# Kernel optimization log

Measured on AMD Instinct MI355X. Metric: run time of the kernel, lower is better.

The kernel has to match this reference:

```python
"""Hybrid chunk-causal encoder trunk: DEPTH layers, each with parallel head groups (Hymba-style).

Each layer:
  h = RMSNorm(x)
  one combined input projection h @ w_in -> columns partitioned into
    group A (chunked gMLP spatial gating, 4 groups x 128 ch): u, v
    group B (differential attention, 4 heads): q (2 x 64 per head), k (2 x 64), v (128)
  A: u*(W_s RMSNorm(v) + b), W_s is 128x128 per group, block-lower-triangular at CHUNK granularity
  B: (softmax(q1 k1^T) - lambda softmax(q2 k2^T)) v, QK-norm, NoPE, chunk-causal mask, 128-query blocks
  per-group output RMSNorm, concat over groups, one output projection, residual add
  h = RMSNorm(x); gated MLP with causal depthwise conv (width 3) on the gate branch; residual add

Inputs: x (BATCH, SEQ, D_MODEL) float32 plus per-layer parameters stacked on a leading DEPTH axis.
Output: (BATCH, SEQ, D_MODEL).
"""
import math
import jax, jax.numpy as jnp
from jax import lax

D_MODEL = 1024
BATCH = 16
SEQ = 2048
DEPTH = 4

CHUNK = 64
MIX_WIDTH = D_MODEL
A_WIDTH = MIX_WIDTH // 2
B_WIDTH = MIX_WIDTH - A_WIDTH
A_HEADS = 4
A_HEAD_DIM = A_WIDTH // A_HEADS
SPATIAL_CHUNK = 128
DIFF_HEADS = 4
DIFF_HEAD_DIM = B_WIDTH // (2 * DIFF_HEADS)
Q_BLOCK = 128
D_FF = 2816
CONV_WIDTH = 3
EPS = 1e-6
IN_WIDTH = 2 * A_WIDTH + 3 * B_WIDTH


def rms_norm(x, w):
    xf = x.astype(jnp.float32)
    y = xf * lax.rsqrt(jnp.mean(xf * xf, axis=-1, keepdims=True) + EPS)
    return (y * w.astype(jnp.float32)).astype(x.dtype)


def chunk_causal_mask(q_pos, k_pos):
    return (k_pos[None, :] // CHUNK) <= (q_pos[:, None] // CHUNK)


def spatial_gating_unit(u, v, v_norm_w, w_s, b_s):
    bsz, seq, heads, dh = v.shape
    v = rms_norm(v, v_norm_w)
    n_chunks = seq // SPATIAL_CHUNK
    pos = jnp.arange(SPATIAL_CHUNK)
    mask = chunk_causal_mask(pos, pos)
    w = jnp.where(mask[None], w_s, jnp.zeros_like(w_s)).astype(v.dtype)
    vc = v.reshape(bsz, n_chunks, SPATIAL_CHUNK, heads, dh)
    mixed = jnp.einsum('hij,bnjhd->bnihd', w, vc) + b_s.T.astype(v.dtype)[None, None, :, :, None]
    return u * mixed.reshape(bsz, seq, heads, dh)


def diff_attention(q, k, v, lam):
    seq = q.shape[1]
    scale = DIFF_HEAD_DIM ** -0.5
    outs = []
    for qb in range(seq // Q_BLOCK):
        start, end = qb * Q_BLOCK, (qb + 1) * Q_BLOCK
        q_blk = q[:, start:end].astype(jnp.float32)
        k_blk = k[:, :end].astype(jnp.float32)
        s = jnp.einsum('bihcd,bjhcd->bhcij', q_blk, k_blk) * scale
        mask = chunk_causal_mask(jnp.arange(start, end), jnp.arange(end))
        s = jnp.where(mask, s, -jnp.inf)
        p = jax.nn.softmax(s, axis=-1)
        a = p[:, :, 0] - lam * p[:, :, 1]
        outs.append(jnp.einsum('bhij,bjhe->bihe', a, v[:, :end].astype(jnp.float32)))
    return jnp.concatenate(outs, axis=1).astype(v.dtype)


def causal_depthwise_conv(g, w, b):
    seq = g.shape[1]
    gp = jnp.pad(g, ((0, 0), (CONV_WIDTH - 1, 0), (0, 0)))
    out = b.astype(g.dtype)
    for tap in range(CONV_WIDTH):
        out = out + w[tap].astype(g.dtype) * gp[:, tap:tap + seq]
    return out


def hybrid_layer(x, layer_idx, norm_attn_w, w_in, gmlp_v_norm_w, spatial_w, spatial_b,
                 gmlp_out_norm_w, q_norm_w, k_norm_w, lambda_q1, lambda_k1, lambda_q2,
                 lambda_k2, diff_out_norm_w, w_out, norm_ffn_w, w_gate, w_up, conv_w,
                 conv_b, w_down):
    bsz, seq, _ = x.shape
    h = rms_norm(x, norm_attn_w)
    proj = h @ w_in
    splits = [A_WIDTH, 2 * A_WIDTH, 2 * A_WIDTH + B_WIDTH, 2 * A_WIDTH + 2 * B_WIDTH]
    a_u, a_v, b_q, b_k, b_v = jnp.split(proj, splits, axis=-1)

    a_u = jax.nn.gelu(a_u, approximate=False).reshape(bsz, seq, A_HEADS, A_HEAD_DIM)
    a_v = jax.nn.gelu(a_v, approximate=False).reshape(bsz, seq, A_HEADS, A_HEAD_DIM)
    a_out = spatial_gating_unit(a_u, a_v, gmlp_v_norm_w, spatial_w, spatial_b)
    a_out = rms_norm(a_out, gmlp_out_norm_w).reshape(bsz, seq, A_WIDTH)

    q = rms_norm(b_q.reshape(bsz, seq, DIFF_HEADS, 2, DIFF_HEAD_DIM), q_norm_w)
    k = rms_norm(b_k.reshape(bsz, seq, DIFF_HEADS, 2, DIFF_HEAD_DIM), k_norm_w)
    v = b_v.reshape(bsz, seq, DIFF_HEADS, 2 * DIFF_HEAD_DIM)
    lambda_init = 0.8 - 0.6 * math.exp(-0.3 * (layer_idx + 1))
    lam = (jnp.exp(jnp.sum(lambda_q1.astype(jnp.float32) * lambda_k1.astype(jnp.float32)))
           - jnp.exp(jnp.sum(lambda_q2.astype(jnp.float32) * lambda_k2.astype(jnp.float32)))
           + lambda_init)
    o = diff_attention(q, k, v, lam)
    b_out = (rms_norm(o, diff_out_norm_w) * (1.0 - lambda_init)).reshape(bsz, seq, B_WIDTH)

    x = x + jnp.concatenate([a_out, b_out], axis=-1) @ w_out

    h = rms_norm(x, norm_ffn_w)
    g = causal_depthwise_conv(h @ w_gate, conv_w, conv_b)
    f = jax.nn.silu(g) * (h @ w_up)
    return x + f @ w_down


def setup_inputs(seed: int = 0) -> dict:
    key = jax.random.key(seed)
    ks = jax.random.split(key, 20)
    f32 = jnp.float32
    L = DEPTH
    res_scale = (2 * DEPTH) ** -0.5

    def nrm(k, shape, scale):
        return jax.random.normal(k, shape, f32) * scale

    return {
        "x": nrm(ks[0], (BATCH, SEQ, D_MODEL), 1.0),
        "norm_attn_w": 1.0 + nrm(ks[1], (L, D_MODEL), 0.02),
        "w_in": nrm(ks[2], (L, D_MODEL, IN_WIDTH), D_MODEL ** -0.5),
        "gmlp_v_norm_w": 1.0 + nrm(ks[3], (L, A_HEADS, A_HEAD_DIM), 0.02),
        "spatial_w": nrm(ks[4], (L, A_HEADS, SPATIAL_CHUNK, SPATIAL_CHUNK), SPATIAL_CHUNK ** -0.5),
        "spatial_b": 1.0 + nrm(ks[5], (L, A_HEADS, SPATIAL_CHUNK), 0.02),
        "gmlp_out_norm_w": 1.0 + nrm(ks[6], (L, A_HEADS, A_HEAD_DIM), 0.02),
        "q_norm_w": 1.0 + nrm(ks[7], (L, DIFF_HEAD_DIM), 0.02),
        "k_norm_w": 1.0 + nrm(ks[8], (L, DIFF_HEAD_DIM), 0.02),
        "lambda_q1": nrm(ks[9], (L, DIFF_HEAD_DIM), 0.1),
        "lambda_k1": nrm(ks[10], (L, DIFF_HEAD_DIM), 0.1),
        "lambda_q2": nrm(ks[11], (L, DIFF_HEAD_DIM), 0.1),
        "lambda_k2": nrm(ks[12], (L, DIFF_HEAD_DIM), 0.1),
        "diff_out_norm_w": 1.0 + nrm(ks[13], (L, 2 * DIFF_HEAD_DIM), 0.02),
        "w_out": nrm(ks[14], (L, MIX_WIDTH, D_MODEL), MIX_WIDTH ** -0.5 * res_scale),
        "norm_ffn_w": 1.0 + nrm(ks[15], (L, D_MODEL), 0.02),
        "w_gate": nrm(ks[16], (L, D_MODEL, D_FF), D_MODEL ** -0.5),
        "w_up": nrm(ks[17], (L, D_MODEL, D_FF), D_MODEL ** -0.5),
        "conv_w": nrm(ks[18], (L, CONV_WIDTH, D_FF), CONV_WIDTH ** -0.5),
        "conv_b": nrm(jax.random.fold_in(ks[18], 1), (L, D_FF), 0.02),
        "w_down": nrm(ks[19], (L, D_FF, D_MODEL), D_FF ** -0.5 * res_scale),
    }


def reference(x, norm_attn_w, w_in, gmlp_v_norm_w, spatial_w, spatial_b, gmlp_out_norm_w,
              q_norm_w, k_norm_w, lambda_q1, lambda_k1, lambda_q2, lambda_k2,
              diff_out_norm_w, w_out, norm_ffn_w, w_gate, w_up, conv_w, conv_b, w_down):
    for layer in range(DEPTH):
        x = hybrid_layer(
            x, layer, norm_attn_w[layer], w_in[layer], gmlp_v_norm_w[layer], spatial_w[layer],
            spatial_b[layer], gmlp_out_norm_w[layer], q_norm_w[layer], k_norm_w[layer],
            lambda_q1[layer], lambda_k1[layer], lambda_q2[layer], lambda_k2[layer],
            diff_out_norm_w[layer], w_out[layer], norm_ffn_w[layer], w_gate[layer], w_up[layer],
            conv_w[layer], conv_b[layer], w_down[layer])
    return x
```

## Files before the change

kernel.hip:

```cpp
#include <hip/hip_runtime.h>
#include <hip/hip_cooperative_groups.h>
#include <cstdio>
#include <cmath>
#include <cstring>

typedef unsigned short bf16_t;
#define DI __device__ __forceinline__

constexpr int T_TOK = 32768, DM = 1024, SEQ = 2048, DFF = 2816, INW = 2560, NLAYER = 4;
constexpr float EPS = 1e-6f;
constexpr float QSCALE = 0.125f * 1.4426950408889634f;

constexpr size_t MiB = 1024ull * 1024ull;
constexpr size_t OFF_XB = 0;
constexpr size_t OFF_R = 64 * MiB;
constexpr size_t OFF_U = OFF_R, OFF_Q = OFF_R + 32 * MiB, OFF_KB = OFF_R + 64 * MiB, OFF_GVT = OFF_R + 96 * MiB, OFF_VT = OFF_R + 128 * MiB, OFF_MIX = OFF_R + 160 * MiB;
constexpr size_t OFF_F = OFF_R, OFF_GB = OFF_R + 176 * MiB, OFF_PB = OFF_R + 188 * MiB, OFF_UB = OFF_R + 200 * MiB;
constexpr size_t OFF_W = 288 * MiB, W_STRIDE = 24 * MiB;
constexpr size_t WO_IN = 0, WO_OUT = 5 * MiB, WO_GU = 7 * MiB, WO_DN = 18 * MiB, WO_SP = 23 * MiB + 512 * 1024;
constexpr size_t OFF_SS1 = 384 * MiB, OFF_SS2 = OFF_SS1 + 256 * 1024, OFF_SSV = OFF_SS2 + 256 * 1024;
constexpr size_t OFF_BAR = 385 * MiB + 512 * 1024;
constexpr size_t OFF_TMP1 = 386 * MiB, OFF_TMP2 = 418 * MiB;

DI int tid_opaque() { int t = threadIdx.x; asm volatile("" : "+v"(t)); return t; }
// ... 229 lines not shown
      s = wave_sum(s); if (lane == 0) SS1[row] = f2fx(s); } }
  { u64* SSV = (u64*)(ws + OFF_SSV); for (int i = gtid; i < T_TOK * 4; i += gsz) SSV[i] = 0ull; }
  { const int lane = tidp & 63, wv = tidp >> 6, n4 = lane & 15, kq = lane >> 4; LAS unsigned char* wl = lds + wv * 9216;
    for (int t = blockIdx.x * 8 + wv; t < NLAYER * 3008; t += gridDim.x * 8) {
      const int l = t / 3008; int r = t - l * 3008; const LP lp = make_lp(p, l);
      const float* src; const float* ks; bf16_t* dst; int ld, K, rt, kt, col;
      if (r < 640) { rt = r % 40; kt = r / 40; dst = (bf16_t*)lp.WinT; K = 1024; ld = INW; ks = lp.norm_attn_w; src = lp.w_in; const int row = 64 * rt + 4 * n4;
        if (row < 1536) { const int L = (row & ~255) + perm_logical(row & 255); col = L < 512 ? L : L + 512; } else { const int q = row - 1536; col = q < 512 ? 512 + q : 1536 + q; } }
      else if (r < 896) { r -= 640; rt = r & 15; kt = r >> 4; dst = (bf16_t*)lp.WoutT; K = 1024; ld = DM; ks = nullptr; src = lp.w_out; col = perm_res(64 * rt + 4 * n4); }
      else if (r < 2304) { r -= 896; rt = r % 88; kt = r / 88; dst = (bf16_t*)lp.WguT; K = 1024; ld = DFF; ks = lp.norm_ffn_w; const int row = 64 * rt + 4 * n4, pn = row >> 8, pp = row & 255;
        src = (pp >> 7) ? lp.w_up : lp.w_gate; const int q = pp & 127; col = 128 * pn + 32 * ((q >> 5) & 3) + 8 * ((q >> 2) & 3) + 4 * ((q >> 4) & 1) + (q & 3); }
      else { r -= 2304; rt = r & 15; kt = r >> 4; dst = (bf16_t*)lp.WdT; K = DFF; ld = DM; ks = nullptr; src = lp.w_down; col = perm_res(64 * rt + 4 * n4); }
      const float* sp = src + (size_t)(64 * kt + 16 * kq) * ld + col;
      f32x4 v[16];
#pragma unroll
      for (int j = 0; j < 16; ++j) v[j] = *(const f32x4*)(sp + (size_t)j * ld);
      if (ks) {
#pragma unroll
        for (int i = 0; i < 4; ++i) { const f32x4 sc = *(const f32x4*)(ks + 64 * kt + 16 * kq + 4 * i); v[4 * i] *= sc[0]; v[4 * i + 1] *= sc[1]; v[4 * i + 2] *= sc[2]; v[4 * i + 3] *= sc[3]; } }
#pragma unroll
      for (int n = 0; n < 4; ++n)
#pragma unroll
        for (int hh = 0; hh < 2; ++hh) { u32x4_t w; w.x = pk2(v[8 * hh][n], v[8 * hh + 1][n]); w.y = pk2(v[8 * hh + 2][n], v[8 * hh + 3][n]); w.z = pk2(v[8 * hh + 4][n], v[8 * hh + 5][n]); w.w = pk2(v[8 * hh + 6][n], v[8 * hh + 7][n]);
          *(LAS u32x4_t*)(wl + (4 * n4 + n) * 144 + (16 * kq + 8 * hh) * 2) = w; }
#pragma unroll
      for (int i = 0; i < 8; ++i) { const int row = 8 * i + (lane >> 3), pc = lane & 7; const u32x4_t w = *(const LAS u32x4_t*)(wl + row * 144 + pc * 16);
        *(u32x4_t*)(dst + (size_t)(64 * rt + row) * K + 64 * kt + pc * 8) = w; }
    }
  }
  for (int l = 0; l < NLAYER; ++l) { const LP lp = make_lp(p, l);
    for (int i = gtid; i < 65536; i += gsz) { const int jj = i & 127, ii = (i >> 7) & 127; ((bf16_t*)lp.Wsp)[i] = ((jj >> 6) <= (ii >> 6)) ? f2bf(lp.sp_w[i]) : (bf16_t)0; } }
}

struct DupOrder : pg8::StaticOrder {
  __device__ bool next(int i, Unit& u) const { return pg8::StaticOrder::next(i >> 1, u); }
};
struct EpiResid {
  static constexpr bool PERM = false, AFTER_DRAIN = false, TWICE = (PROBE_EPI_ACE != 0);
  const float* base32; float* out32; bf16_t* XB; u64* SS;
  DI void operator()(const f32x4 (&acc)[2][2][4][2], const Unit& u, int wr, int wc, int fr, int fq) const {
    const int row0 = u.pm * 256 + wr * 64 + fr, col0 = u.pn * 256 + wc * 32 + 8 * fq;
    if (base32) {
      f32x4 nb[2][2];
#pragma unroll
      for (int bj = 0; bj < 2; ++bj)
#pragma unroll
        for (int n = 0; n < 2; ++n) nb[bj][n] = *(const f32x4*)(base32 + (size_t)row0 * DM + col0 + bj * 128 + n * 4);
#pragma unroll
      for (int g = 0; g < 8; ++g) { const int ai = g >> 2, m = g & 3; const int row = row0 + ai * 128 + m * 16; const size_t ro = (size_t)row * DM + col0; float ss = 0.f;
        f32x4 cbv[2][2];
#pragma unroll
        for (int bj = 0; bj < 2; ++bj)
#pragma unroll
          for (int n = 0; n < 2; ++n) cbv[bj][n] = nb[bj][n];
        if (g < 7) { const int r2 = row0 + ((g + 1) >> 2) * 128 + ((g + 1) & 3) * 16;
#pragma unroll
          for (int bj = 0; bj < 2; ++bj)
#pragma unroll
            for (int n = 0; n < 2; ++n) nb[bj][n] = *(const f32x4*)(base32 + (size_t)r2 * DM + col0 + bj * 128 + n * 4); }
#pragma unroll
        for (int bj = 0; bj < 2; ++bj) { const f32x4 v0 = acc[ai][bj][m][0] + cbv[bj][0], v1 = acc[ai][bj][m][1] + cbv[bj][1];
          u32x4_t w; w.x = pk2(v0[0], v0[1]); w.y = pk2(v0[2], v0[3]); w.z = pk2(v1[0], v1[1]); w.w = pk2(v1[2], v1[3]); *(u32x4_t*)(XB + ro + bj * 128) = w;
          ss += ((v0[0] * v0[0] + v0[1] * v0[1]) + (v0[2] * v0[2] + v0[3] * v0[3])) + ((v1[0] * v1[0] + v1[1] * v1[1]) + (v1[2] * v1[2] + v1[3] * v1[3])); }
        ss += __shfl_xor(ss, 16); ss += __shfl_xor(ss, 32); if (fq == 0) fx_add(SS + row, ss);
        asm volatile("" ::: "memory"); }
    } else {
// ... 28 lines not shown
#pragma unroll
    for (int g = 0; g < 8; ++g) rsv[g] = SS1[row0 + (g >> 2) * 128 + (g & 3) * 16];
    if (region == 0) {
#pragma unroll
      for (int g = 0; g < 8; ++g) { const int ai = g >> 2, m = g & 3; const int row = row0 + ai * 128 + m * 16; const float rs = rs1024(rsv[g]);
#pragma unroll
        for (int bj = 0; bj < 2; ++bj) { const f32x4 a = acc[ai][bj][m][0] * rs, b = acc[ai][bj][m][1] * rs; u32x4_t w;
          w.x = pk2(gelu1(a[0]), gelu1(a[1])); w.y = pk2(gelu1(a[2]), gelu1(a[3])); w.z = pk2(gelu1(b[0]), gelu1(b[1])); w.w = pk2(gelu1(b[2]), gelu1(b[3]));
          *(u32x4_t*)(U + (size_t)row * 512 + u.pn * 256 + lc0 + 32 * bj) = w; } }
    } else {
      const bool isq = region == 1; const float* wp = (isq ? qw : kw) + 8 * fq; bf16_t* dst = (isq ? Q : KB) + (u.pn & 1) * 256 + lc0; const float sc = isq ? QSCALE : 1.0f;
      f32x4 wv[2][2];
#pragma unroll
      for (int bj = 0; bj < 2; ++bj)
#pragma unroll
        for (int n = 0; n < 2; ++n) wv[bj][n] = *(const f32x4*)(wp + 32 * bj + 4 * n);
#pragma unroll
      for (int g = 0; g < 8; ++g) { const int ai = g >> 2, m = g & 3; const int row = row0 + ai * 128 + m * 16; const float rs = rs1024(rsv[g]); float ss = 0.f; f32x4 v[2][2];
#pragma unroll
        for (int bj = 0; bj < 2; ++bj)
#pragma unroll
          for (int n = 0; n < 2; ++n) { v[bj][n] = acc[ai][bj][m][n] * rs; const f32x4 t = v[bj][n]; ss += (t[0] * t[0] + t[1] * t[1]) + (t[2] * t[2] + t[3] * t[3]); }
        ss += __shfl_xor(ss, 16); ss += __shfl_xor(ss, 32);
        const float r2 = rsqrtf(ss * (1.0f / 64.0f) + EPS) * sc;
#pragma unroll
        for (int bj = 0; bj < 2; ++bj) { const f32x4 a = v[bj][0] * r2 * wv[bj][0], b = v[bj][1] * r2 * wv[bj][1]; u32x4_t w;
          w.x = pk2(a[0], a[1]); w.y = pk2(a[2], a[3]); w.z = pk2(b[0], b[1]); w.w = pk2(b[2], b[3]);
          *(u32x4_t*)(dst + (size_t)row * 512 + 32 * bj) = w; } }
    }
  }
};
struct EpiA2 {
  static constexpr bool PERM = false, AFTER_DRAIN = false, TWICE = (PROBE_EPI_ACE != 0);
  const u64* SS1; bf16_t *GVT, *VT; u64* SSV;
  DI void operator()(const f32x4 (&acc)[2][2][4][2], const Unit& u, int wr, int wc, int fr, int fq) const {
    const int colbase = u.pn * 256 + wc * 32;
    f32x4 rs[2][2];
#pragma unroll
    for (int bj = 0; bj < 2; ++bj)
#pragma unroll
      for (int n = 0; n < 2; ++n) { const u64* sp = SS1 + colbase + bj * 128 + n * 16 + 4 * fq; rs[bj][n] = (f32x4){rs1024(sp[0]), rs1024(sp[1]), rs1024(sp[2]), rs1024(sp[3])}; }
    if (u.pm < 2) {
#pragma unroll
      for (int ai = 0; ai < 2; ++ai) { const int head = 2 * u.pm + ai;
#pragma unroll
        for (int bj = 0; bj < 2; ++bj)
#pragma unroll
          for (int n = 0; n < 2; ++n) { f32x4 sq = (f32x4){0.f, 0.f, 0.f, 0.f}; const int tok = colbase + bj * 128 + n * 16 + 4 * fq;
#pragma unroll
            for (int m = 0; m < 4; ++m) { const int row = u.pm * 256 + ai * 128 + wr * 64 + m * 16 + fr;
              const f32x4 a = acc[ai][bj][m][n] * rs[bj][n]; f32x4 g; g[0] = gelu1(a[0]); g[1] = gelu1(a[1]); g[2] = gelu1(a[2]); g[3] = gelu1(a[3]);
              u32x2_t w; w.x = pk2(g[0], g[1]); w.y = pk2(g[2], g[3]); *(u32x2_t*)(GVT + (size_t)row * T_TOK + tok) = w; sq += g * g; }
#pragma unroll
            for (int e = 0; e < 4; ++e) sq[e] = row_sum16(sq[e]);
            if (fr == 0) {
#pragma unroll
              for (int e = 0; e < 4; ++e) fx_add(SSV + (size_t)(tok + e) * 4 + head, sq[e]); }
            asm volatile("" ::: "memory"); } }
    } else {
#pragma unroll
      for (int ai = 0; ai < 2; ++ai)
#pragma unroll
        for (int m = 0; m < 4; ++m) { const int row = (u.pm - 2) * 256 + ai * 128 + wr * 64 + m * 16 + fr;
#pragma unroll
          for (int bj = 0; bj < 2; ++bj)
#pragma unroll
            for (int n = 0; n < 2; ++n) { const f32x4 a = acc[ai][bj][m][n] * rs[bj][n]; u32x2_t w; w.x = pk2(a[0], a[1]); w.y = pk2(a[2], a[3]);
              *(u32x2_t*)(VT + (size_t)row * T_TOK + colbase + bj * 128 + n * 16 + 8 * (fq & 1) + 4 * (fq >> 1)) = w; } }
    }
  }
};
struct EpiD {
  static constexpr bool PERM = false, AFTER_DRAIN = false, TWICE = (PROBE_EPI_D != 0);
  const u64* SS2; const float *cw, *cb; bf16_t* F; float *GB, *PB, *UB;
  DI void operator()(const f32x4 (&acc)[2][2][4][2], const Unit& u, int wr, int wc, int fr, int fq) const {
    const int cbase = u.pn * 128 + wc * 32 + 8 * fq;
    const int rb0 = u.pm * 256 + wr * 64;
    u64 rsv[8]; f32x4 w0[2], w1[2], w2[2], bb[2];
#pragma unroll
    for (int g = 0; g < 8; ++g) rsv[g] = SS2[rb0 + (g >> 2) * 128 + (g & 3) * 16 + fr];
#pragma unroll
    for (int n = 0; n < 2; ++n) { w0[n] = *(const f32x4*)(cw + cbase + 4 * n); w1[n] = *(const f32x4*)(cw + DFF + cbase + 4 * n); w2[n] = *(const f32x4*)(cw + 2 * DFF + cbase + 4 * n); bb[n] = *(const f32x4*)(cb + cbase + 4 * n); }
#pragma unroll
    for (int ai = 0; ai < 2; ++ai) {
      const int rb = rb0 + ai * 128, bd = rb >> 6;
      float rs[4];
#pragma unroll
      for (int m = 0; m < 4; ++m) rs[m] = rs1024(rsv[ai * 4 + m]);
      unsigned fo[4][4];
#pragma unroll
      for (int n = 0; n < 2; ++n) {
        const int cn = cbase + 4 * n;
        f32x4 pg, ug, gg; float fv[4][4];
#pragma unroll
        for (int e = 0; e < 4; ++e) {
          float G[4], r1[4], r2[4];
#pragma unroll
          for (int m = 0; m < 4; ++m) { G[m] = acc[ai][0][m][n][e] * rs[m]; r1[m] = dpp_ror1(G[m]); r2[m] = dpp_ror2(G[m]); }
#pragma unroll
          for (int m = 0; m < 4; ++m) {
            const float p1 = (fr >= 1) ? r1[m] : (m > 0 ? r1[m > 0 ? m - 1 : 0] : 0.f);
            const float p2 = (fr >= 2) ? r2[m] : (m > 0 ? r2[m > 0 ? m - 1 : 0] : 0.f);
            const float g = w2[n][e] * G[m] + w1[n][e] * p1 + w0[n][e] * p2 + bb[n][e];
            const float uv = acc[ai][1][m][n][e] * rs[m];
            if (m == 0) { pg[e] = g; ug[e] = uv; }
            if (m == 3) gg[e] = G[3];
            fv[m][e] = g * __builtin_amdgcn_rcpf(1.0f + __expf(-g)) * uv;
          }
        }
#pragma unroll
        for (int m = 0; m < 4; ++m) { fo[m][2 * n] = pk2(fv[m][0], fv[m][1]); fo[m][2 * n + 1] = pk2(fv[m][2], fv[m][3]); }
        if (fr < 2) { *(f32x4*)(PB + (size_t)(bd * 2 + fr) * DFF + cn) = pg; *(f32x4*)(UB + (size_t)(bd * 2 + fr) * DFF + cn) = ug; }
        if (fr >= 14) { *(f32x4*)(GB + (size_t)(bd * 2 + fr - 14) * DFF + cn) = gg; }
      }
#pragma unroll
      for (int m = 0; m < 4; ++m) {
        if (!(m == 0 && fr < 2)) { u32x4_t w; w.x = fo[m][0]; w.y = fo[m][1]; w.z = fo[m][2]; w.w = fo[m][3]; *(u32x4_t*)(F + (size_t)(rb + 16 * m + fr) * DFF + cbase) = w; }
      }
    }
  }
};
DI void fixup_phase(const LP& lp, unsigned char* ws, int vcu, int loc) {
  const float *GB = (const float*)(ws + OFF_GB), *PB = (const float*)(ws + OFF_PB), *UB = (const float*)(ws + OFF_UB); bf16_t* F = (bf16_t*)(ws + OFF_F);
  const int t_ = tid_opaque(); const int w0 = loc ? (vcu >> 5) * 90112 + (vcu & 31) * 512 + t_ : blockIdx.x * 512 + t_, wend = loc ? ((vcu >> 5) + 1) * 90112 : 512 * 2 * 704, gsz = loc ? 32 * 512 : gridDim.x * 512;
  for (int w = w0; w < wend; w += gsz) {
    const int c = (w % 704) * 4, j = (w / 704) & 1, bd = w / 1408;
    f32x4 g = *(const f32x4*)(PB + (size_t)(bd * 2 + j) * DFF + c);
    if (bd & 31) { const f32x4 gm1 = *(const f32x4*)(GB + (size_t)((bd - 1) * 2 + 1) * DFF + c); const f32x4 w0 = *(const f32x4*)(lp.conv_w + c);
      if (j == 0) { const f32x4 gm2 = *(const f32x4*)(GB + (size_t)((bd - 1) * 2) * DFF + c); const f32x4 w1 = *(const f32x4*)(lp.conv_w + DFF + c); g += w1 * gm1 + w0 * gm2; }
      else g += w0 * gm1; }
    const f32x4 uv = *(const f32x4*)(UB + (size_t)(bd * 2 + j) * DFF + c); float f[4];
#pragma unroll
    for (int e = 0; e < 4; ++e) f[e] = g[e] * __builtin_amdgcn_rcpf(1.0f + __expf(-g[e])) * uv[e];
    u32x2_t o; o.x = pk2(f[0], f[1]); o.y = pk2(f[2], f[3]);
    *(u32x2_t*)(F + (size_t)(bd * 64 + j) * DFF + c) = o;
  }
}

DI void spatial_phase(const LP& lp, unsigned char* ws, LAS unsigned char* lds, int vcu, int loc) {
  const bf16_t *U = (const bf16_t*)(ws + OFF_U), *GVT = (const bf16_t*)(ws + OFF_GVT); const u64* SSV = (const u64*)(ws + OFF_SSV); bf16_t* MIX = (bf16_t*)(ws + OFF_MIX);
  constexpr int TB = 32768;
  LAS float* sr = (LAS float*)(lds + 2 * TB);
  const int tid = tid_opaque(), lane = tid & 63, w = __builtin_amdgcn_readfirstlane(tid >> 6), l15 = lane & 15, kq = lane >> 4;
#define SP_STAGE(item, buf) do { const int h_ = (item) & 3, t_ = ((item) >> 2) * 128; _Pragma("unroll") for (int i = 0; i < 4; ++i) { const int P = (w * 4 + i) * 64 + lane, row = P >> 4, pc = (P & 15) ^ (row & 15); \
    __builtin_amdgcn_global_load_lds((const unsigned*)(GVT + (size_t)(h_ * 128 + row) * T_TOK + t_ + pc * 8), (LAS unsigned*)(lds + (buf) * TB + (w * 4 + i) * 1024), 16, 0, 0); } } while (0)
  LAS float* vn_l = sr + 128; LAS float* on_l = vn_l + 512; LAS float* sb_l = on_l + 512;
  const int it_step = loc ? 1 : (int)gridDim.x, it_end = loc ? vcu * 4 + 4 : 1024;
  int it = loc ? vcu * 4 : (int)blockIdx.x, buf = 0;
  if (it < it_end) SP_STAGE(it, 0);
  { const float a = lp.v_norm_w[tid], b = lp.out_norm_w[tid], c = lp.sp_b[tid]; vn_l[tid] = a; on_l[tid] = b; sb_l[tid] = c; }
  asm volatile("s_waitcnt vmcnt(0)" ::: "memory");
  __syncthreads();
  const int x_lane = l15 * 256 + ((kq ^ l15) << 4);
  const int i0 = 16 * w, nks = (w < 4) ? 2 : 4;
  u32x4_t rawN[4]; u32x2_t urN[8]; u64 ssvN = 0ull;
#define SP_LOADREGS(item) do { const int h_ = (item) & 3, t_ = ((item) >> 2) * 128; \
    _Pragma("unroll") for (int ks = 0; ks < 4; ++ks) rawN[ks] = (ks < nks) ? *(const u32x4_t*)(lp.Wsp + (size_t)(h_ * 128 + i0 + l15) * 128 + ks * 32 + kq * 8) : (u32x4_t){0u, 0u, 0u, 0u}; \
    _Pragma("unroll") for (int dt = 0; dt < 8; ++dt) urN[dt] = *(const u32x2_t*)(U + (size_t)(t_ + i0 + l15) * 512 + h_ * 128 + 16 * dt + 4 * kq); \
    ssvN = (tid < 128) ? SSV[(size_t)(t_ + tid) * 4 + h_] : 0ull; } while (0)
  if (it < it_end) SP_LOADREGS(it);
  for (; it < it_end; it += it_step, buf ^= 1) {
    const int h = it & 3, tok0 = (it >> 2) * 128, irow = tok0 + i0 + l15;
    u32x4_t raw[4]; u32x2_t ur[8];
#pragma unroll
    for (int ks = 0; ks < 4; ++ks) raw[ks] = rawN[ks];
#pragma unroll
    for (int dt = 0; dt < 8; ++dt) ur[dt] = urN[dt];
    const u64 ssv = ssvN;
    const float bias = sb_l[h * 128 + i0 + l15];
    const int nit = it + it_step;
    if (nit < it_end) { SP_STAGE(nit, buf ^ 1); SP_LOADREGS(nit); }
    if (tid < 128) sr[tid] = rsqrtf(fx2f(ssv) * (1.0f / 128.0f) + EPS);
    __syncthreads();
    bf16x8 yf[4];
#pragma unroll
    for (int ks = 0; ks < 4; ++ks) { const LAS float* sp = sr + ks * 32 + kq * 8; const u32x4_t r = raw[ks]; u32x4_t o;
      o.x = pk2(bflo(r.x) * sp[0], bfhi(r.x) * sp[1]); o.y = pk2(bflo(r.y) * sp[2], bfhi(r.y) * sp[3]); o.z = pk2(bflo(r.z) * sp[4], bfhi(r.z) * sp[5]); o.w = pk2(bflo(r.w) * sp[6], bfhi(r.w) * sp[7]);
      yf[ks] = __builtin_bit_cast(bf16x8, o); }
    const LAS unsigned char* tb = lds + buf * TB;
    float o[8][4]; float ss = 0.f;
#pragma unroll
    for (int dt = 0; dt < 8; ++dt) {
      f32x4 acc = (f32x4){0.f, 0.f, 0.f, 0.f};
#pragma unroll
      for (int ks = 0; ks < 4; ++ks) if (ks < nks) {
        const bf16x8 xf = *(const LAS bf16x8*)(tb + dt * 4096 + (x_lane ^ (ks << 6)));
        acc = __builtin_amdgcn_mfma_f32_16x16x32_bf16(xf, yf[ks], acc, 0, 0, 0); }
      const int d0 = 16 * dt + 4 * kq; const f32x4 wv = *(const LAS f32x4*)(vn_l + h * 128 + d0);
      o[dt][0] = bflo(ur[dt].x) * (acc[0] * wv[0] + bias); o[dt][1] = bfhi(ur[dt].x) * (acc[1] * wv[1] + bias); o[dt][2] = bflo(ur[dt].y) * (acc[2] * wv[2] + bias); o[dt][3] = bfhi(ur[dt].y) * (acc[3] * wv[3] + bias);
      ss += (o[dt][0] * o[dt][0] + o[dt][1] * o[dt][1]) + (o[dt][2] * o[dt][2] + o[dt][3] * o[dt][3]);
    }
    ss += __shfl_xor(ss, 16); ss += __shfl_xor(ss, 32);
    const float rs = rsqrtf(ss * (1.0f / 128.0f) + EPS);
#pragma unroll
    for (int dt = 0; dt < 8; ++dt) { const int d0 = 16 * dt + 4 * kq; const f32x4 wo = *(const LAS f32x4*)(on_l + h * 128 + d0);
      u32x2_t q; q.x = pk2(o[dt][0] * rs * wo[0], o[dt][1] * rs * wo[1]); q.y = pk2(o[dt][2] * rs * wo[2], o[dt][3] * rs * wo[3]);
      *(u32x2_t*)(MIX + (size_t)irow * 1024 + h * 128 + d0) = q; }
    asm volatile("s_waitcnt vmcnt(8)" ::: "memory");
    __syncthreads();
  }
#undef SP_STAGE
#undef SP_LOADREGS
}

DI void attn_phase(const MParams& p, int l, LAS unsigned char* lds, int vcu) {
  unsigned char* ws = p.ws;
  const bf16_t *Q = (const bf16_t*)(ws + OFF_Q), *KB = (const bf16_t*)(ws + OFF_KB), *VT = (const bf16_t*)(ws + OFF_VT); bf16_t* MIX = (bf16_t*)(ws + OFF_MIX);
  constexpr int KBUF = 16384, VBUF = 16384, STG = KBUF + VBUF, QOFF = 3 * STG;
  static_assert(QOFF + 65536 <= LDS_BYTES, "attention LDS");
  const unsigned sv0 = __builtin_amdgcn_readfirstlane(((volatile LAS unsigned*)(lds + 131072))[0]), sv1 = __builtin_amdgcn_readfirstlane(((volatile LAS unsigned*)(lds + 131072))[1]), sv2 = __builtin_amdgcn_readfirstlane(((volatile LAS unsigned*)(lds + 131072))[2]), sv3 = __builtin_amdgcn_readfirstlane(((volatile LAS unsigned*)(lds + 131072))[3]);
  __syncthreads();
  const float lambda_init = 0.8f - 0.6f * expf(-0.3f * (float)(l + 1));
  const float* dnw = p.in[13] + l * 128;
#pragma unroll 1
  for (int pi = vcu; pi < 256; pi += gridDim.x) {
    const int b = pi >> 4, h = (pi >> 2) & 3, j = pi & 3;
#pragma unroll 1
    for (int it = 0; it < 2; ++it) {
      const int tid = tid_opaque(), lane = tid & 63, w = __builtin_amdgcn_readfirstlane(tid >> 6), l31 = lane & 31, hh = lane >> 5;
      const int qb = it ? j : 7 - j, t0 = b * 2048 + 256 * qb, ntl = 4 * qb + 4, ntw = 4 * qb + (w >> 1) + 1;
#pragma unroll
      for (int i = 0; i < 8; ++i) { const int P = (w * 8 + i) * 64 + lane, row = P >> 4, pos = P & 15, pc = pos ^ (row & 15);
        __builtin_amdgcn_global_load_lds((const unsigned*)(Q + (size_t)(t0 + row) * 512 + h * 128 + pc * 8), (LAS unsigned*)(lds + QOFF + (w * 8 + i) * 1024), 16, 0, 0); }
      const bf16_t* kbase = KB + (size_t)(b * 2048) * 512 + h * 128; const bf16_t* vbase = VT + (size_t)(h * 128) * T_TOK + b * 2048;
      int koff[2], voff[2];
#pragma unroll
      for (int i = 0; i < 2; ++i) { const int P = (w * 2 + i) * 64 + lane; { const int row = P >> 4, pos = P & 15, pc = pos ^ (row & 15); koff[i] = row * 512 + pc * 8; }
        { const int row = P >> 3, pos = P & 7, pc = pos ^ ((row >> 1) & 7); voff[i] = row * T_TOK + pc * 8; } }
#define ATT_STAGE(kt, buf) do { _Pragma("unroll") for (int i = 0; i < 2; ++i) { \
        __builtin_amdgcn_global_load_lds((const unsigned*)(kbase + (size_t)(kt) * (64 * 512) + koff[i]), (LAS unsigned*)(lds + (buf) * STG + (w * 2 + i) * 1024), 16, 0, 0); \
        __builtin_amdgcn_global_load_lds((const unsigned*)(vbase + (kt) * 64 + voff[i]), (LAS unsigned*)(lds + (buf) * STG + KBUF + (w * 2 + i) * 1024), 16, 0, 0); } } while (0)
#define ATT_STAGE_AT(kt, soff) do { _Pragma("unroll") for (int i = 0; i < 2; ++i) { \
        __builtin_amdgcn_global_load_lds((const unsigned*)(kbase + (size_t)(kt) * (64 * 512) + koff[i]), (LAS unsigned*)(lds + (soff) + (w * 2 + i) * 1024), 16, 0, 0); \
        __builtin_amdgcn_global_load_lds((const unsigned*)(vbase + (kt) * 64 + voff[i]), (LAS unsigned*)(lds + (soff) + KBUF + (w * 2 + i) * 1024), 16, 0, 0); } } while (0)
      ATT_STAGE(0, 0);
      if (ntl > 1) { ATT_STAGE(1, 1); asm volatile("s_waitcnt vmcnt(4)" ::: "memory"); } else asm volatile("s_waitcnt vmcnt(0)" ::: "memory");
      __syncthreads();
      int st_cur = 0, st_pre = 2 * STG;
      f32x16 O[2][4];
#pragma unroll
      for (int c = 0; c < 2; ++c)
#pragma unroll
        for (int bk = 0; bk < 4; ++bk)
#pragma unroll
          for (int i = 0; i < 16; ++i) O[c][bk][i] = 0.f;
      float lsum[2] = {0.f, 0.f};
      const int qr = 32 * w + l31;
      int k_lane = l31 * 256 + ((hh ^ (l31 & 15)) << 4), q_lane = QOFF + qr * 256 + ((hh ^ (qr & 15)) << 4), v_lane = KBUF + l31 * 128 + ((hh ^ ((l31 >> 1) & 7)) << 4);
#pragma unroll 1
      for (int kt = 0; kt < ntl; ++kt) {
        if (kt + 2 < ntl) ATT_STAGE_AT(kt + 2, st_pre);
        if (kt < ntw) {
          asm volatile("" : "+v"(k_lane), "+v"(q_lane), "+v"(v_lane));
          const LAS unsigned char* tb = lds + st_cur;
#pragma unroll
          for (int kb = 0; kb < 2; ++kb) {
            bf16x8 pf[2][2];
#pragma unroll
            for (int c = 0; c < 2; ++c) {
              f32x16 S;
#pragma unroll
// ... 127 lines not shown
    __syncthreads();
}

#define XB_LSUB(j)  (3456 + 64 * (j))
#define XB_LGEN(j)  (4480 + 64 * (j))
#define XB_ALL_WORDS 5504
__device__ __forceinline__ void xcd_local_barrier(const XcdBarrier& b) {
    asm volatile("s_waitcnt vmcnt(0)" ::: "memory");
    __syncthreads();
    if (threadIdx.x == 0) {
        unsigned* bar = b.bar;
        __builtin_amdgcn_s_waitcnt(0);
        const unsigned nloc = b.st[0];
        const unsigned old = xb_add(&bar[XB_LSUB(b.x)], 1u);
        const unsigned gen = old / nloc;
        if (old + 1u == (gen + 1u) * nloc) xb_add(&bar[XB_LGEN(b.x)], 1u);
        else XB_SPIN(xb_ld(&bar[XB_LGEN(b.x)]) == gen, bar);
        __builtin_amdgcn_fence(__ATOMIC_ACQUIRE, "agent");
        asm volatile("s_waitcnt vmcnt(0)" ::: "memory");
    }
    __syncthreads();
}

DI void zero_u64(u64* p, int n, int vcu, int loc) {
  const int t = tid_opaque();
  if (loc) { const int per = n >> 3; u64* q = p + (size_t)(vcu >> 5) * per; for (int i = (vcu & 31) * 512 + t; i < per; i += 32 * 512) __hip_atomic_store(q + i, 0ull, __ATOMIC_RELAXED, __HIP_MEMORY_SCOPE_AGENT); }
  else for (int i = blockIdx.x * 512 + t; i < n; i += gridDim.x * 512) __hip_atomic_store(p + i, 0ull, __ATOMIC_RELAXED, __HIP_MEMORY_SCOPE_AGENT);
}
typedef pg8::StaticOrder OrderACE;
DI void phaseA(const MParams& p, int l, LAS unsigned char* lds, int cx, int vcu, int loc) {
  unsigned char* ws = p.ws; const bf16_t* XB = (const bf16_t*)(ws + OFF_XB); const bf16_t* WinT = (const bf16_t*)(ws + OFF_W + (size_t)l * W_STRIDE + WO_IN); const u64* SS1 = (const u64*)(ws + OFF_SS1);
  zero_u64((u64*)(ws + OFF_SS2), T_TOK, vcu, loc);
  { pg8::Gemm g{XB, WinT, T_TOK, 1536, DM}; OrderACE S; S.init(T_TOK, 1536, gridDim.x, cx);
    EpiA1 E{SS1, (bf16_t*)(ws + OFF_U), (bf16_t*)(ws + OFF_Q), (bf16_t*)(ws + OFF_KB), p.in[7] + l * 64, p.in[8] + l * 64}; pg8::gemm_phase<EpiA1, OrderACE>(lds, g, S, E); }
  { pg8::Gemm g{WinT + (size_t)1536 * DM, XB, 1024, T_TOK, DM}; OrderACE S; S.init(1024, T_TOK, gridDim.x, cx);
    EpiA2 E{SS1, (bf16_t*)(ws + OFF_GVT), (bf16_t*)(ws + OFF_VT), (u64*)(ws + OFF_SSV)}; pg8::gemm_phase<EpiA2, OrderACE>(lds, g, S, E); }
}
DI void phaseCE(const MParams& p, int l, bool isC, LAS unsigned char* lds, int cx, int vcu, int loc) {
  unsigned char* ws = p.ws; const unsigned char* wb = ws + OFF_W + (size_t)l * W_STRIDE;
  if (isC) zero_u64((u64*)(ws + OFF_SS1), T_TOK, vcu, loc);
  pg8::Gemm g{(const bf16_t*)(ws + (isC ? OFF_MIX : OFF_F)), (const bf16_t*)(wb + (isC ? WO_OUT : WO_DN)), T_TOK, DM, isC ? DM : DFF}; OrderACE S; S.init(T_TOK, DM, gridDim.x, cx);
  EpiResid E{(isC && l == 0) ? p.in[0] : nullptr, (!isC && l == NLAYER - 1) ? p.out : nullptr, (bf16_t*)(ws + OFF_XB), (u64*)(ws + (isC ? OFF_SS2 : OFF_SS1))}; pg8::gemm_phase<EpiResid, OrderACE>(lds, g, S, E);
}
DI void phaseD(const MParams& p, int l, LAS unsigned char* lds, int cx, int vcu, int loc) {
  unsigned char* ws = p.ws;
  zero_u64((u64*)(ws + OFF_SSV), T_TOK * 4, vcu, loc);
  pg8::Gemm g{(const bf16_t*)(ws + OFF_XB), (const bf16_t*)(ws + OFF_W + (size_t)l * W_STRIDE + WO_GU), T_TOK, 2 * DFF, DM};
#if PROBE_EPI_D
  DupOrder S;
#else
  pg8::StaticOrder S;
#endif
  S.init(T_TOK, 2 * DFF, gridDim.x, cx);
  EpiD E{(const u64*)(ws + OFF_SS2), p.in[18] + (size_t)l * 3 * DFF, p.in[19] + (size_t)l * DFF, (bf16_t*)(ws + OFF_F), (float*)(ws + OFF_GB), (float*)(ws + OFF_PB), (float*)(ws + OFF_UB)};
#if PROBE_EPI_D
  pg8::gemm_phase<EpiD, DupOrder>(lds, g, S, E);
#else
  pg8::gemm_phase<EpiD, pg8::StaticOrder>(lds, g, S, E);
#endif
}

__global__ void __launch_bounds__(512) k_run(MParams p) {
  extern __shared__ __attribute__((aligned(16))) unsigned char lds_raw[];
  LAS unsigned char* lds = (LAS unsigned char*)lds_raw;
  cg::grid_group grid = cg::this_grid();
  if (threadIdx.x < 4) ((LAS unsigned*)(lds + 131072))[threadIdx.x] = 0u;
  __syncthreads();
  XcdBarrier xbar = xcd_barrier_post((unsigned*)(p.ws + OFF_BAR), (volatile LAS unsigned*)(lds + 131072));
  if (p.ph_lo < 0) grid.sync();
  for (int ph = p.ph_lo; ph < p.ph_hi; ++ph) {
    const volatile LAS unsigned* stw = (const volatile LAS unsigned*)(lds + 131072);
    const int loc = (ph > 0) ? (int)__builtin_amdgcn_readfirstlane(stw[3]) : 0, rk = (int)__builtin_amdgcn_readfirstlane(stw[2]);
#define RUN_PHASES(LOC, CX, VCU) do { const int l = (ph - 1) / 6, s = (ph - 1) % 6; \
      if (s == 0) phaseA(p, l, lds, (CX), (VCU), (LOC)); \
      else if (s == 1) { attn_phase(p, l, lds, (VCU)); const LP lp = make_lp(p, l); spatial_phase(lp, p.ws, lds, (VCU), (LOC)); } \
      else if (s == 2 || s == 5) phaseCE(p, l, s == 2, lds, (CX), (VCU), (LOC)); \
      else if (s == 3) phaseD(p, l, lds, (CX), (VCU), (LOC)); \
      else { const LP lp = make_lp(p, l); fixup_phase(lp, p.ws, (VCU), (LOC)); } } while (0)
    if (ph == 0) prologue(p, lds);
    else if (loc) RUN_PHASES(1, rk * 8 + (int)xbar.x, (int)xbar.x * 32 + rk);
    else RUN_PHASES(0, (int)blockIdx.x, (int)blockIdx.x);
#undef RUN_PHASES
    if (ph + 1 < p.ph_hi) {
      const int sx = (ph - 1) % 6;
      if (ph == 0 || !loc || sx == 2 || sx == 5) {
        xcd_barrier(xbar);
        if (ph == 0) {
          if (threadIdx.x == 0) { unsigned ok = (gridDim.x == 256u) ? 1u : 0u;
            for (unsigned j = 0; j < 16; ++j) { const unsigned c = xb_ld(&xbar.bar[XB_XCNT(j)]); if (c != (j < 8 ? 32u : 0u)) ok = 0u; }
            ((volatile LAS unsigned*)(lds + 131072))[3] = ok; }
          __syncthreads();
        }
      } else xcd_local_barrier(xbar);
    }
  }
}

extern "C" void kernel_launch(void* const* d_in, const int* in_sizes, int n_in, void* d_out, int out_size, void* d_ws, size_t ws_size, hipStream_t stream) {
  static int grid_blocks = 0;
  if (!grid_blocks) {
    (void)hipFuncSetAttribute((const void*)k_run, hipFuncAttributeMaxDynamicSharedMemorySize, LDS_BYTES);
    int dev = 0, cus = 0, per_cu = 0; (void)hipGetDevice(&dev); (void)hipDeviceGetAttribute(&cus, hipDeviceAttributeMultiprocessorCount, dev);
    (void)hipOccupancyMaxActiveBlocksPerMultiprocessor(&per_cu, (const void*)k_run, 512, LDS_BYTES); if (per_cu < 1) per_cu = 1;
    grid_blocks = cus * per_cu; if (grid_blocks > 256) grid_blocks = 256;
  }
  MParams mp; memset(&mp, 0, sizeof(mp));
  for (int i = 0; i < 21; ++i) mp.in[i] = (const float*)d_in[i];
  mp.out = (float*)d_out; mp.ws = (unsigned char*)d_ws; mp.ph_lo = 0; mp.ph_hi = 1 + 6 * NLAYER;
  (void)hipMemsetAsync((unsigned char*)d_ws + OFF_BAR, 0, 5504 * sizeof(unsigned), stream);
  void* args[] = {&mp};
  hipError_t e = hipLaunchCooperativeKernel((const void*)k_run, dim3(grid_blocks), dim3(512), args, LDS_BYTES, stream);
  if (e != hipSuccess) fprintf(stderr, "cooperative launch failed: %s (grid %d)\n", hipGetErrorString(e), grid_blocks);
}
```

Measured before the change: 4.380 ms.

## Give each XCD private activation buffers and drop cross-XCD barriers in local mode

```diff
diff --git a/kernel.hip b/kernel.hip
--- a/kernel.hip
+++ b/kernel.hip
@@ -285,6 +285,16 @@
     for (int i = gtid; i < 65536; i += gsz) { const int jj = i & 127, ii = (i >> 7) & 127; ((bf16_t*)lp.Wsp)[i] = ((jj >> 6) <= (ii >> 6)) ? f2bf(lp.sp_w[i]) : (bf16_t)0; } }
 }
 
+enum { RB_U = 0, RB_Q, RB_KB, RB_GVT, RB_VT, RB_MIX, RB_F, RB_GB, RB_PB, RB_UB };
+template <int W> DI unsigned char* rbuf(unsigned char* ws, int vcu, int loc) {
+  constexpr size_t goff = W == RB_U ? OFF_U : W == RB_Q ? OFF_Q : W == RB_KB ? OFF_KB : W == RB_GVT ? OFF_GVT : W == RB_VT ? OFF_VT : W == RB_MIX ? OFF_MIX : W == RB_F ? OFF_F : W == RB_GB ? OFF_GB : W == RB_PB ? OFF_PB : OFF_UB;
+  if (!loc) return ws + goff;
+  constexpr size_t KiB = 1024;
+  constexpr size_t loff = W == RB_U ? 0 : W == RB_Q ? 4 * MiB : W == RB_KB ? 8 * MiB : W == RB_GVT ? 12 * MiB : W == RB_VT ? 16 * MiB : W == RB_MIX ? 20 * MiB : W == RB_F ? 0 : W == RB_GB ? 22 * MiB : W == RB_PB ? 22 * MiB + 1536 * KiB : 25 * MiB;
+  constexpr size_t bias = (W == RB_U || W == RB_Q || W == RB_KB) ? (size_t)4096 * 512 * 2 : (W == RB_GVT || W == RB_VT) ? (size_t)4096 * 2 : W == RB_MIX ? (size_t)4096 * 1024 * 2 : W == RB_F ? (size_t)4096 * DFF * 2 : (size_t)64 * 2 * DFF * 4;
+  const size_t x = (size_t)(vcu >> 5);
+  return ws + OFF_R + x * (28 * MiB) + loff - x * bias;
+}
 struct DupOrder : pg8::StaticOrder {
   __device__ bool next(int i, Unit& u) const { return pg8::StaticOrder::next(i >> 1, u); }
 };
@@ -379,7 +389,7 @@
 };
 struct EpiA2 {
   static constexpr bool PERM = false, AFTER_DRAIN = false, TWICE = (PROBE_EPI_ACE != 0);
-  const u64* SS1; bf16_t *GVT, *VT; u64* SSV;
+  const u64* SS1; bf16_t *GVT, *VT; u64* SSV; int vtp;
   DI void operator()(const f32x4 (&acc)[2][2][4][2], const Unit& u, int wr, int wc, int fr, int fq) const {
     const int colbase = u.pn * 256 + wc * 32;
     f32x4 rs[2][2];
@@ -397,7 +407,7 @@
 #pragma unroll
             for (int m = 0; m < 4; ++m) { const int row = u.pm * 256 + ai * 128 + wr * 64 + m * 16 + fr;
               const f32x4 a = acc[ai][bj][m][n] * rs[bj][n]; f32x4 g; g[0] = gelu1(a[0]); g[1] = gelu1(a[1]); g[2] = gelu1(a[2]); g[3] = gelu1(a[3]);
-              u32x2_t w; w.x = pk2(g[0], g[1]); w.y = pk2(g[2], g[3]); *(u32x2_t*)(GVT + (size_t)row * T_TOK + tok) = w; sq += g * g; }
+              u32x2_t w; w.x = pk2(g[0], g[1]); w.y = pk2(g[2], g[3]); *(u32x2_t*)(GVT + (size_t)row * vtp + tok) = w; sq += g * g; }
 #pragma unroll
             for (int e = 0; e < 4; ++e) sq[e] = row_sum16(sq[e]);
             if (fr == 0) {
@@ -413,7 +423,7 @@
           for (int bj = 0; bj < 2; ++bj)
 #pragma unroll
             for (int n = 0; n < 2; ++n) { const f32x4 a = acc[ai][bj][m][n] * rs[bj][n]; u32x2_t w; w.x = pk2(a[0], a[1]); w.y = pk2(a[2], a[3]);
-              *(u32x2_t*)(VT + (size_t)row * T_TOK + colbase + bj * 128 + n * 16 + 8 * (fq & 1) + 4 * (fq >> 1)) = w; } }
+              *(u32x2_t*)(VT + (size_t)row * vtp + colbase + bj * 128 + n * 16 + 8 * (fq & 1) + 4 * (fq >> 1)) = w; } }
     }
   }
 };
@@ -468,7 +478,7 @@
   }
 };
 DI void fixup_phase(const LP& lp, unsigned char* ws, int vcu, int loc) {
-  const float *GB = (const float*)(ws + OFF_GB), *PB = (const float*)(ws + OFF_PB), *UB = (const float*)(ws + OFF_UB); bf16_t* F = (bf16_t*)(ws + OFF_F);
+  const float *GB = (const float*)rbuf<RB_GB>(ws, vcu, loc), *PB = (const float*)rbuf<RB_PB>(ws, vcu, loc), *UB = (const float*)rbuf<RB_UB>(ws, vcu, loc); bf16_t* F = (bf16_t*)rbuf<RB_F>(ws, vcu, loc);
   const int t_ = tid_opaque(); const int w0 = loc ? (vcu >> 5) * 90112 + (vcu & 31) * 512 + t_ : blockIdx.x * 512 + t_, wend = loc ? ((vcu >> 5) + 1) * 90112 : 512 * 2 * 704, gsz = loc ? 32 * 512 : gridDim.x * 512;
   for (int w = w0; w < wend; w += gsz) {
     const int c = (w % 704) * 4, j = (w / 704) & 1, bd = w / 1408;
@@ -485,12 +495,13 @@
 }
 
 DI void spatial_phase(const LP& lp, unsigned char* ws, LAS unsigned char* lds, int vcu, int loc) {
-  const bf16_t *U = (const bf16_t*)(ws + OFF_U), *GVT = (const bf16_t*)(ws + OFF_GVT); const u64* SSV = (const u64*)(ws + OFF_SSV); bf16_t* MIX = (bf16_t*)(ws + OFF_MIX);
+  const bf16_t *U = (const bf16_t*)rbuf<RB_U>(ws, vcu, loc), *GVT = (const bf16_t*)rbuf<RB_GVT>(ws, vcu, loc); const u64* SSV = (const u64*)(ws + OFF_SSV); bf16_t* MIX = (bf16_t*)rbuf<RB_MIX>(ws, vcu, loc);
+  const int vtp = loc ? 4096 : T_TOK;
   constexpr int TB = 32768;
   LAS float* sr = (LAS float*)(lds + 2 * TB);
   const int tid = tid_opaque(), lane = tid & 63, w = __builtin_amdgcn_readfirstlane(tid >> 6), l15 = lane & 15, kq = lane >> 4;
 #define SP_STAGE(item, buf) do { const int h_ = (item) & 3, t_ = ((item) >> 2) * 128; _Pragma("unroll") for (int i = 0; i < 4; ++i) { const int P = (w * 4 + i) * 64 + lane, row = P >> 4, pc = (P & 15) ^ (row & 15); \
-    __builtin_amdgcn_global_load_lds((const unsigned*)(GVT + (size_t)(h_ * 128 + row) * T_TOK + t_ + pc * 8), (LAS unsigned*)(lds + (buf) * TB + (w * 4 + i) * 1024), 16, 0, 0); } } while (0)
+    __builtin_amdgcn_global_load_lds((const unsigned*)(GVT + (size_t)(h_ * 128 + row) * vtp + t_ + pc * 8), (LAS unsigned*)(lds + (buf) * TB + (w * 4 + i) * 1024), 16, 0, 0); } } while (0)
   LAS float* vn_l = sr + 128; LAS float* on_l = vn_l + 512; LAS float* sb_l = on_l + 512;
   const int it_step = loc ? 1 : (int)gridDim.x, it_end = loc ? vcu * 4 + 4 : 1024;
   int it = loc ? vcu * 4 : (int)blockIdx.x, buf = 0;
@@ -550,9 +561,10 @@
 #undef SP_LOADREGS
 }
 
-DI void attn_phase(const MParams& p, int l, LAS unsigned char* lds, int vcu) {
+DI void attn_phase(const MParams& p, int l, LAS unsigned char* lds, int vcu, int loc) {
   unsigned char* ws = p.ws;
-  const bf16_t *Q = (const bf16_t*)(ws + OFF_Q), *KB = (const bf16_t*)(ws + OFF_KB), *VT = (const bf16_t*)(ws + OFF_VT); bf16_t* MIX = (bf16_t*)(ws + OFF_MIX);
+  const bf16_t *Q = (const bf16_t*)rbuf<RB_Q>(ws, vcu, loc), *KB = (const bf16_t*)rbuf<RB_KB>(ws, vcu, loc), *VT = (const bf16_t*)rbuf<RB_VT>(ws, vcu, loc); bf16_t* MIX = (bf16_t*)rbuf<RB_MIX>(ws, vcu, loc);
+  const int vtp = loc ? 4096 : T_TOK;
   constexpr int KBUF = 16384, VBUF = 16384, STG = KBUF + VBUF, QOFF = 3 * STG;
   static_assert(QOFF + 65536 <= LDS_BYTES, "attention LDS");
   const unsigned sv0 = __builtin_amdgcn_readfirstlane(((volatile LAS unsigned*)(lds + 131072))[0]), sv1 = __builtin_amdgcn_readfirstlane(((volatile LAS unsigned*)(lds + 131072))[1]), sv2 = __builtin_amdgcn_readfirstlane(((volatile LAS unsigned*)(lds + 131072))[2]), sv3 = __builtin_amdgcn_readfirstlane(((volatile LAS unsigned*)(lds + 131072))[3]);
@@ -569,11 +581,11 @@
 #pragma unroll
       for (int i = 0; i < 8; ++i) { const int P = (w * 8 + i) * 64 + lane, row = P >> 4, pos = P & 15, pc = pos ^ (row & 15);
         __builtin_amdgcn_global_load_lds((const unsigned*)(Q + (size_t)(t0 + row) * 512 + h * 128 + pc * 8), (LAS unsigned*)(lds + QOFF + (w * 8 + i) * 1024), 16, 0, 0); }
-      const bf16_t* kbase = KB + (size_t)(b * 2048) * 512 + h * 128; const bf16_t* vbase = VT + (size_t)(h * 128) * T_TOK + b * 2048;
+      const bf16_t* kbase = KB + (size_t)(b * 2048) * 512 + h * 128; const bf16_t* vbase = VT + (size_t)(h * 128) * vtp + b * 2048;
       int koff[2], voff[2];
 #pragma unroll
       for (int i = 0; i < 2; ++i) { const int P = (w * 2 + i) * 64 + lane; { const int row = P >> 4, pos = P & 15, pc = pos ^ (row & 15); koff[i] = row * 512 + pc * 8; }
-        { const int row = P >> 3, pos = P & 7, pc = pos ^ ((row >> 1) & 7); voff[i] = row * T_TOK + pc * 8; } }
+        { const int row = P >> 3, pos = P & 7, pc = pos ^ ((row >> 1) & 7); voff[i] = row * vtp + pc * 8; } }
 #define ATT_STAGE(kt, buf) do { _Pragma("unroll") for (int i = 0; i < 2; ++i) { \
         __builtin_amdgcn_global_load_lds((const unsigned*)(kbase + (size_t)(kt) * (64 * 512) + koff[i]), (LAS unsigned*)(lds + (buf) * STG + (w * 2 + i) * 1024), 16, 0, 0); \
         __builtin_amdgcn_global_load_lds((const unsigned*)(vbase + (kt) * 64 + voff[i]), (LAS unsigned*)(lds + (buf) * STG + KBUF + (w * 2 + i) * 1024), 16, 0, 0); } } while (0)
@@ -767,14 +779,14 @@
   unsigned char* ws = p.ws; const bf16_t* XB = (const bf16_t*)(ws + OFF_XB); const bf16_t* WinT = (const bf16_t*)(ws + OFF_W + (size_t)l * W_STRIDE + WO_IN); const u64* SS1 = (const u64*)(ws + OFF_SS1);
   zero_u64((u64*)(ws + OFF_SS2), T_TOK, vcu, loc);
   { pg8::Gemm g{XB, WinT, T_TOK, 1536, DM}; OrderACE S; S.init(T_TOK, 1536, gridDim.x, cx);
-    EpiA1 E{SS1, (bf16_t*)(ws + OFF_U), (bf16_t*)(ws + OFF_Q), (bf16_t*)(ws + OFF_KB), p.in[7] + l * 64, p.in[8] + l * 64}; pg8::gemm_phase<EpiA1, OrderACE>(lds, g, S, E); }
+    EpiA1 E{SS1, (bf16_t*)rbuf<RB_U>(ws, vcu, loc), (bf16_t*)rbuf<RB_Q>(ws, vcu, loc), (bf16_t*)rbuf<RB_KB>(ws, vcu, loc), p.in[7] + l * 64, p.in[8] + l * 64}; pg8::gemm_phase<EpiA1, OrderACE>(lds, g, S, E); }
   { pg8::Gemm g{WinT + (size_t)1536 * DM, XB, 1024, T_TOK, DM}; OrderACE S; S.init(1024, T_TOK, gridDim.x, cx);
-    EpiA2 E{SS1, (bf16_t*)(ws + OFF_GVT), (bf16_t*)(ws + OFF_VT), (u64*)(ws + OFF_SSV)}; pg8::gemm_phase<EpiA2, OrderACE>(lds, g, S, E); }
+    EpiA2 E{SS1, (bf16_t*)rbuf<RB_GVT>(ws, vcu, loc), (bf16_t*)rbuf<RB_VT>(ws, vcu, loc), (u64*)(ws + OFF_SSV), loc ? 4096 : T_TOK}; pg8::gemm_phase<EpiA2, OrderACE>(lds, g, S, E); }
 }
 DI void phaseCE(const MParams& p, int l, bool isC, LAS unsigned char* lds, int cx, int vcu, int loc) {
   unsigned char* ws = p.ws; const unsigned char* wb = ws + OFF_W + (size_t)l * W_STRIDE;
   if (isC) zero_u64((u64*)(ws + OFF_SS1), T_TOK, vcu, loc);
-  pg8::Gemm g{(const bf16_t*)(ws + (isC ? OFF_MIX : OFF_F)), (const bf16_t*)(wb + (isC ? WO_OUT : WO_DN)), T_TOK, DM, isC ? DM : DFF}; OrderACE S; S.init(T_TOK, DM, gridDim.x, cx);
+  pg8::Gemm g{(const bf16_t*)(isC ? rbuf<RB_MIX>(ws, vcu, loc) : rbuf<RB_F>(ws, vcu, loc)), (const bf16_t*)(wb + (isC ? WO_OUT : WO_DN)), T_TOK, DM, isC ? DM : DFF}; OrderACE S; S.init(T_TOK, DM, gridDim.x, cx);
   EpiResid E{(isC && l == 0) ? p.in[0] : nullptr, (!isC && l == NLAYER - 1) ? p.out : nullptr, (bf16_t*)(ws + OFF_XB), (u64*)(ws + (isC ? OFF_SS2 : OFF_SS1))}; pg8::gemm_phase<EpiResid, OrderACE>(lds, g, S, E);
 }
 DI void phaseD(const MParams& p, int l, LAS unsigned char* lds, int cx, int vcu, int loc) {
@@ -787,7 +799,7 @@
   pg8::StaticOrder S;
 #endif
   S.init(T_TOK, 2 * DFF, gridDim.x, cx);
-  EpiD E{(const u64*)(ws + OFF_SS2), p.in[18] + (size_t)l * 3 * DFF, p.in[19] + (size_t)l * DFF, (bf16_t*)(ws + OFF_F), (float*)(ws + OFF_GB), (float*)(ws + OFF_PB), (float*)(ws + OFF_UB)};
+  EpiD E{(const u64*)(ws + OFF_SS2), p.in[18] + (size_t)l * 3 * DFF, p.in[19] + (size_t)l * DFF, (bf16_t*)rbuf<RB_F>(ws, vcu, loc), (float*)rbuf<RB_GB>(ws, vcu, loc), (float*)rbuf<RB_PB>(ws, vcu, loc), (float*)rbuf<RB_UB>(ws, vcu, loc)};
 #if PROBE_EPI_D
   pg8::gemm_phase<EpiD, DupOrder>(lds, g, S, E);
 #else
@@ -805,20 +817,21 @@
   if (p.ph_lo < 0) grid.sync();
   for (int ph = p.ph_lo; ph < p.ph_hi; ++ph) {
     const volatile LAS unsigned* stw = (const volatile LAS unsigned*)(lds + 131072);
-    const int loc = (ph > 0) ? (int)__builtin_amdgcn_readfirstlane(stw[3]) : 0, rk = (int)__builtin_amdgcn_readfirstlane(stw[2]);
+    const int loc = (ph > 0) ? (int)__builtin_amdgcn_readfirstlane(stw[3]) : 0;
+    const int xv = loc ? (int)xbar.x : (int)(blockIdx.x & 7), rv = loc ? (int)__builtin_amdgcn_readfirstlane(stw[2]) : (int)(blockIdx.x >> 3);
 #define RUN_PHASES(LOC, CX, VCU) do { const int l = (ph - 1) / 6, s = (ph - 1) % 6; \
       if (s == 0) phaseA(p, l, lds, (CX), (VCU), (LOC)); \
-      else if (s == 1) { attn_phase(p, l, lds, (VCU)); const LP lp = make_lp(p, l); spatial_phase(lp, p.ws, lds, (VCU), (LOC)); } \
+      else if (s == 1) { attn_phase(p, l, lds, (VCU), (LOC)); const LP lp = make_lp(p, l); spatial_phase(lp, p.ws, lds, (VCU), (LOC)); } \
       else if (s == 2 || s == 5) phaseCE(p, l, s == 2, lds, (CX), (VCU), (LOC)); \
       else if (s == 3) phaseD(p, l, lds, (CX), (VCU), (LOC)); \
       else { const LP lp = make_lp(p, l); fixup_phase(lp, p.ws, (VCU), (LOC)); } } while (0)
     if (ph == 0) prologue(p, lds);
-    else if (loc) RUN_PHASES(1, rk * 8 + (int)xbar.x, (int)xbar.x * 32 + rk);
-    else RUN_PHASES(0, (int)blockIdx.x, (int)blockIdx.x);
+    else RUN_PHASES(1, rv * 8 + xv, xv * 32 + rv);
 #undef RUN_PHASES
     if (ph + 1 < p.ph_hi) {
       const int sx = (ph - 1) % 6;
-      if (ph == 0 || !loc || sx == 2 || sx == 5) {
+      (void)sx;
+      if (ph == 0 || !loc) {
         xcd_barrier(xbar);
         if (ph == 0) {
           if (threadIdx.x == 0) { unsigned ok = (gridDim.x == 256u) ? 1u : 0u;
@@ -837,7 +850,7 @@
     (void)hipFuncSetAttribute((const void*)k_run, hipFuncAttributeMaxDynamicSharedMemorySize, LDS_BYTES);
     int dev = 0, cus = 0, per_cu = 0; (void)hipGetDevice(&dev); (void)hipDeviceGetAttribute(&cus, hipDeviceAttributeMultiprocessorCount, dev);
     (void)hipOccupancyMaxActiveBlocksPerMultiprocessor(&per_cu, (const void*)k_run, 512, LDS_BYTES); if (per_cu < 1) per_cu = 1;
-    grid_blocks = cus * per_cu; if (grid_blocks > 256) grid_blocks = 256;
+    grid_blocks = 256;
   }
   MParams mp; memset(&mp, 0, sizeof(mp));
   for (int i = 0; i < 21; ++i) mp.in[i] = (const float*)d_in[i];
```

Measured after the change: 4.307 ms, median of 2. About the same (-1.7%).
